# Kernel tuning notes

Hardware: AMD Instinct MI355X
Metric: run time of the kernel (lower is better)

Reference implementation:

```python
"""Hybrid streaming-encoder trunk: DEPTH layers of a Griffin-style gated parallel-branch block.

Each layer:
  h  = x + W_out( sigmoid(gA) * PoolMixer(u_pool) + sigmoid(gB) * DiffAttn(q, k, v) )
       where [u_pool | q | k | v | gA | gB] = RMSNorm(x) @ W_in  (one combined input projection)
  x' = h + SwiGLU(RMSNorm(h))
All token mixers are chunk-causal with CHUNK = 64 frames.

Inputs:  x (BATCH, SEQ, D_MODEL) float32 plus per-layer stacked parameters.
Output:  (BATCH, SEQ, D_MODEL).
"""
import math
import jax, jax.numpy as jnp
from jax import lax
import numpy as np

D_MODEL = 1024
BATCH = 1
SEQ = 16384
DEPTH = 4

CHUNK = 64
QBLK = 128
POOL_WIDTH = D_MODEL
POOL_GROUPS = 4
POOL_GROUP = POOL_WIDTH // POOL_GROUPS
POOL_WINDOWS = (2, 4, 8, 16)
DIFF_QK_DIM = 128
DIFF_V_DIM = 2 * DIFF_QK_DIM
DIFF_HEADS = D_MODEL // DIFF_V_DIM
DIFF_QK_WIDTH = DIFF_HEADS * 2 * DIFF_QK_DIM
DIFF_V_WIDTH = DIFF_HEADS * DIFF_V_DIM
ROT_DIM = DIFF_QK_DIM // 4
ROPE_THETA = 500000.0
N_BRANCHES = 2
IN_WIDTH = POOL_WIDTH + 2 * DIFF_QK_WIDTH + DIFF_V_WIDTH + N_BRANCHES * D_MODEL
FFN_HIDDEN = -(-8 * D_MODEL // (3 * 256)) * 256
NORM_EPS = 1e-6


def rmsnorm(x, g):
    xf = x.astype(jnp.float32)
    y = xf * lax.rsqrt(jnp.mean(xf * xf, axis=-1, keepdims=True) + NORM_EPS)
    return (y * g.astype(jnp.float32)).astype(x.dtype)


def rotary_tables(seq, dtype):
    pos = jnp.arange(seq, dtype=jnp.float32)
    inv_freq = ROPE_THETA ** (-jnp.arange(0, ROT_DIM, 2, dtype=jnp.float32) / ROT_DIM)
    ang = pos[:, None] * inv_freq[None, :]
    return jnp.cos(ang).astype(dtype), jnp.sin(ang).astype(dtype)


def apply_partial_rotary(t, cos, sin):
    half = ROT_DIM // 2
    t1, t2, rest = t[..., :half], t[..., half:ROT_DIM], t[..., ROT_DIM:]
    return jnp.concatenate([t1 * cos - t2 * sin, t2 * cos + t1 * sin, rest], axis=-1)


def pool_mixer(u, w_pool, scale):
    b, s, _ = u.shape
    ug = u.reshape(b, s, POOL_GROUPS, POOL_GROUP)
    t_idx = jnp.arange(s, dtype=jnp.float32)[None, :, None]
    outs = []
    for gi, w in enumerate(POOL_WINDOWS):
        xg = ug[:, :, gi, :].astype(jnp.float32)
        c = jnp.cumsum(xg, axis=1)
        c_shift = jnp.pad(c, ((0, 0), (w, 0), (0, 0)))[:, :s]
        count = jnp.minimum(t_idx + 1.0, float(w))
        outs.append((c - c_shift) / count - xg)
    pooled = jnp.stack(outs, axis=2).astype(u.dtype)
    y = jnp.einsum('bsgc,gcd->bsgd', pooled, w_pool)
    return y.reshape(b, s, POOL_WIDTH) * scale


def diff_attention(q, k, v, lam):
    b, h, _, s, d = q.shape
    nblk = s // QBLK
    chunk_ids = jnp.arange(s) // CHUNK
    qb = q.reshape(b, h, 2, nblk, QBLK, d).transpose(3, 0, 1, 2, 4, 5)
    qc = chunk_ids.reshape(nblk, QBLK)
    scale = DIFF_QK_DIM ** -0.5
    neg = jnp.finfo(jnp.float32).min

    def one_block(args):
        qi, ci = args
        sc = jnp.einsum('bhcqd,bhckd->bhcqk', qi, k).astype(jnp.float32) * scale
        mask = ci[:, None] >= chunk_ids[None, :]
        p = jax.nn.softmax(jnp.where(mask, sc, neg), axis=-1)
        a = p[:, :, 0] - lam * p[:, :, 1]
        return jnp.einsum('bhqk,bhkv->bhqv', a.astype(v.dtype), v)

    out = lax.map(one_block, (qb, qc))
    return out.transpose(1, 2, 0, 3, 4).reshape(b, h, s, DIFF_V_DIM)


def setup_inputs(seed: int = 0) -> dict:
    key = jax.random.key(seed)
    ks = jax.random.split(key, 16)
    f32 = jnp.float32
    nrm = lambda k, shp, std: jax.random.normal(k, shp, f32) * std
    return {
        "x": jax.random.normal(ks[0], (BATCH, SEQ, D_MODEL), f32),
        "norm1_g": 1.0 + nrm(ks[1], (DEPTH, D_MODEL), 0.02),
        "w_in": nrm(ks[2], (DEPTH, D_MODEL, IN_WIDTH), D_MODEL ** -0.5),
        "q_norm_g": 1.0 + nrm(ks[3], (DEPTH, DIFF_QK_DIM), 0.02),
        "k_norm_g": 1.0 + nrm(ks[4], (DEPTH, DIFF_QK_DIM), 0.02),
        "lam_q1": nrm(ks[5], (DEPTH, DIFF_QK_DIM), 0.1),
        "lam_k1": nrm(ks[6], (DEPTH, DIFF_QK_DIM), 0.1),
        "lam_q2": nrm(ks[7], (DEPTH, DIFF_QK_DIM), 0.1),
        "lam_k2": nrm(ks[8], (DEPTH, DIFF_QK_DIM), 0.1),
        "subln_g": 1.0 + nrm(ks[9], (DEPTH, DIFF_V_DIM), 0.02),
        "pool_w": nrm(ks[10], (DEPTH, POOL_GROUPS, POOL_GROUP, POOL_GROUP), POOL_GROUP ** -0.5),
        "pool_scale": 1.0 + nrm(ks[11], (DEPTH, POOL_WIDTH), 0.02),
        "w_out": nrm(ks[12], (DEPTH, D_MODEL, D_MODEL), D_MODEL ** -0.5),
        "norm2_g": 1.0 + nrm(ks[13], (DEPTH, D_MODEL), 0.02),
        "w_ffn_in": nrm(ks[14], (DEPTH, D_MODEL, 2 * FFN_HIDDEN), D_MODEL ** -0.5),
        "w_ffn_out": nrm(ks[15], (DEPTH, FFN_HIDDEN, D_MODEL), FFN_HIDDEN ** -0.5),
    }


def reference(x, norm1_g, w_in, q_norm_g, k_norm_g, lam_q1, lam_k1, lam_q2, lam_k2,
              subln_g, pool_w, pool_scale, w_out, norm2_g, w_ffn_in, w_ffn_out):
    b, s, _ = x.shape
    cos, sin = rotary_tables(s, x.dtype)
    splits = np.cumsum([POOL_WIDTH, DIFF_QK_WIDTH, DIFF_QK_WIDTH, DIFF_V_WIDTH, D_MODEL]).tolist()
    for i in range(DEPTH):
        lam_init = 0.8 - 0.6 * math.exp(-0.3 * i)
        xn = rmsnorm(x, norm1_g[i])
        proj = xn @ w_in[i]
        u_pool, q, k, v, g_a, g_b = jnp.split(proj, splits, axis=-1)
        q = q.reshape(b, s, DIFF_HEADS, 2, DIFF_QK_DIM).transpose(0, 2, 3, 1, 4)
        k = k.reshape(b, s, DIFF_HEADS, 2, DIFF_QK_DIM).transpose(0, 2, 3, 1, 4)
        q = apply_partial_rotary(rmsnorm(q, q_norm_g[i]), cos, sin)
        k = apply_partial_rotary(rmsnorm(k, k_norm_g[i]), cos, sin)
        v = v.reshape(b, s, DIFF_HEADS, DIFF_V_DIM).transpose(0, 2, 1, 3)
        lam = (jnp.exp(jnp.sum(lam_q1[i].astype(jnp.float32) * lam_k1[i].astype(jnp.float32)))
               - jnp.exp(jnp.sum(lam_q2[i].astype(jnp.float32) * lam_k2[i].astype(jnp.float32)))
               + lam_init)
        o = diff_attention(q, k, v, lam)
        o = rmsnorm(o, subln_g[i]) * (1.0 - lam_init)
        attn_out = o.transpose(0, 2, 1, 3).reshape(b, s, DIFF_V_WIDTH)
        pool_out = pool_mixer(u_pool, pool_w[i], pool_scale[i])
        merged = jax.nn.sigmoid(g_a) * pool_out + jax.nn.sigmoid(g_b) * attn_out
        x = x + merged @ w_out[i]
        hn = rmsnorm(x, norm2_g[i])
        gate, up = jnp.split(hn @ w_ffn_in[i], 2, axis=-1)
        x = x + (jax.nn.silu(gate) * up) @ w_ffn_out[i]
    return x
```

## Files before the change

kernel.hip:

```cpp
#include <hip/hip_runtime.h>
#include <hip/hip_cooperative_groups.h>
#include <cstdio>
#include <cstdint>
#include <cmath>
namespace cg = cooperative_groups;

#define LAS __attribute__((address_space(3)))
typedef unsigned short bf16_t;
typedef short bf16x8 __attribute__((ext_vector_type(8)));
typedef float f32x4 __attribute__((ext_vector_type(4)));
typedef float f32x16 __attribute__((ext_vector_type(16)));
typedef unsigned u32x4 __attribute__((ext_vector_type(4)));
typedef unsigned u32x2 __attribute__((ext_vector_type(2)));

constexpr int M = 16384, D = 1024, NIN = 6144, FF = 2816, NFF2 = 5632, DEPTH = 4;
constexpr float NORM_EPS = 1e-6f;
constexpr float QSC = 0.08838834764831845f * 1.4426950408889634f;
constexpr size_t ACT_ELEMS = (size_t)M * D;

constexpr size_t MiB = 1u << 20;
constexpr size_t SZ_WIN = (size_t)NIN * D * 2, SZ_WOUT = (size_t)D * D * 2, SZ_WFF = (size_t)NFF2 * D * 2, SZ_WFO = (size_t)D * FF * 2, SZ_POOL = 4 * 256 * 256 * 2;
constexpr size_t OFF_WIN = 0, OFF_WOUT = OFF_WIN + SZ_WIN, OFF_WFF = OFF_WOUT + SZ_WOUT, OFF_WFO = OFF_WFF + SZ_WFF, OFF_POOL = OFF_WFO + SZ_WFO, LAYER_W = OFF_POOL + SZ_POOL;
static_assert(LAYER_W == 31 * MiB, "weights per layer");
constexpr size_t WS_W = 0;
// ... 65 lines not shown
                if (og + 1u == (tg + 1u) * nx) xb_add(&bar[XB_TOPGEN], 1u);
                else XB_SPIN(xb_ld(&bar[XB_TOPGEN]) == tg, bar);
                __builtin_amdgcn_fence(__ATOMIC_ACQUIRE, "agent");
                xb_add(&bar[XB_XGEN(x)], 1u);
                asm volatile("s_waitcnt vmcnt(0)" ::: "memory");
            } else {
                XB_SPIN(xb_ld(&bar[XB_XGEN(x)]) == gen, bar);
                __builtin_amdgcn_fence(__ATOMIC_ACQUIRE, "agent");
                asm volatile("s_waitcnt vmcnt(0)" ::: "memory");
            }
        }
    }
    __syncthreads();
}
__device__ __forceinline__ float xor32_sum(float v) { auto rr = __builtin_amdgcn_permlane32_swap(__float_as_uint(v), __float_as_uint(v), false, false); return __uint_as_float(rr[0]) + __uint_as_float(rr[1]); }
__device__ __forceinline__ float xor32_get(float v, int hi) { auto rr = __builtin_amdgcn_permlane32_swap(__float_as_uint(v), __float_as_uint(v), false, false); return hi ? __uint_as_float(rr[0]) : __uint_as_float(rr[1]); }
__device__ __forceinline__ float xor16_sum(float v) { return v + __uint_as_float((unsigned)__builtin_amdgcn_ds_swizzle((int)__float_as_uint(v), 0x401F)); }
__device__ __forceinline__ float wave_sum_rl(float v) { float s = 0.f;
#pragma unroll
    for (int i = 0; i < 64; ++i) s += __uint_as_float((unsigned)__builtin_amdgcn_readlane((int)__float_as_uint(v), i));
    return s; }
__device__ __forceinline__ float wave_max_rl(float v) { float s = 0.f;
#pragma unroll
    for (int i = 0; i < 64; ++i) s = fmaxf(s, __uint_as_float((unsigned)__builtin_amdgcn_readlane((int)__float_as_uint(v), i)));
    return s; }
#define LDS_BAR() do { asm volatile("s_waitcnt lgkmcnt(0)" ::: "memory"); __builtin_amdgcn_s_barrier(); asm volatile("" ::: "memory"); } while (0)

namespace pg8 {
constexpr int BM = 256, BK = 64, HALF = 128, HTB = HALF * BK * 2, NXCD = 8, WGM = 8;
__device__ __forceinline__ int lds_byte(int r, int c) { const int st = (r >> 4) * 2 + (c >> 5), rr = r & 15, cc = c & 31, ob = rr * 64 + cc * 2; return st * 1024 + (ob ^ (((ob >> 9) & 1) << 5)); }
__device__ __forceinline__ void stage_rc(int b, int& R, int& C) { const int st = b / 1024, sb = b % 1024, swz = sb ^ (((sb >> 9) & 1) << 5); R = (st >> 1) * 16 + swz / 64; C = (st & 1) * 32 + (swz % 64) / 2; }
__device__ __forceinline__ int perm32(int rho) { const int n = rho >> 4, i = rho & 15; return 8 * (i >> 2) + 4 * n + (i & 3); }

struct Unit { int pm, pn; };
struct Gemm { const bf16_t* A; const bf16_t* Bt; int lda, ldb, K, a_cpn; };

struct StaticOrder {
    int nM, nN, nwg, G, c;
    __device__ void init(int M_, int N_, int G_, int c_) { nM = M_ / BM; nN = N_ / BM; nwg = nM * nN; G = G_; c = c_; }
    __device__ bool next(int i, Unit& u) const {
        const long L = (long)i * G + c; if (L >= nwg) return false;
        int wgid = (int)L; { const int q = nwg / NXCD, r = nwg % NXCD, xcd = wgid % NXCD, off = wgid / NXCD; wgid = (xcd < r ? xcd * (q + 1) : r * (q + 1) + (xcd - r) * q) + off; }
        const int nig = WGM * nN, gid = wgid / nig, fm = gid * WGM, gsz = (nM - fm) < WGM ? (nM - fm) : WGM;
        u.pm = fm + ((wgid % nig) % gsz); u.pn = (wgid % nig) / gsz; return true;
    }
};


struct EpiIn {
    static constexpr bool PERM = true, AFTER_DRAIN = false;
    unsigned char* ws; const float* gq; const float* gk; LAS float* xl;
    __device__ __forceinline__ void operator()(f32x4 (&acc)[2][2][4][2], const Unit& u, int wr, int wc, int fr, int fq, int wid, int lane, int ui) const {
        bf16_t* out0 = (bf16_t*)(ws + WS_ACT); const float* rcos = (const float*)(ws + WS_COS); const float* rsin = (const float*)(ws + WS_SIN);
        const LAS float* rsl = xl + XL_BYTES / 4 + ui * 256;
        const int kind = u.pn >> 2, cb = (u.pn & 3) * 256;
        bf16_t* dst = out0 + (size_t)kind * ACT_ELEMS;
        const int row0 = u.pm * BM + wr * 64 + fr, colw = wc * 32 + 8 * fq;
#pragma unroll
        for (int ai = 0; ai < 2; ++ai)
#pragma unroll
            for (int m = 0; m < 4; ++m) {
                const float rs = rsl[ai * HALF + wr * 64 + m * 16 + fr];
#pragma unroll
                for (int bj = 0; bj < 2; ++bj)
#pragma unroll
                    for (int n = 0; n < 2; ++n) acc[ai][bj][m][n] *= rs;
                if (m & 1) __builtin_amdgcn_sched_barrier(0);
            }
        if (kind == 1 || kind == 2) {
            const float* g = (kind == 1) ? gq : gk;
#pragma unroll
            for (int ai = 0; ai < 2; ++ai)
#pragma unroll
                for (int m = 0; m < 4; ++m)
#pragma unroll
                    for (int bj = 0; bj < 2; ++bj) {
                        const f32x4 a = acc[ai][bj][m][0], b = acc[ai][bj][m][1];
                        float ss = (a[0] * a[0] + a[1] * a[1]) + (a[2] * a[2] + a[3] * a[3]) + (b[0] * b[0] + b[1] * b[1]) + (b[2] * b[2] + b[3] * b[3]);
                        ss = xor32_sum(xor16_sum(ss));
                        if (fq == 0) xl[((ai * HALF + wr * 64 + m * 16 + fr) * 2 + bj) * 4 + wc] = ss;
                    }
            LDS_BAR();
            const f32x4 g0 = *(const f32x4*)(g + colw), g1 = *(const f32x4*)(g + colw + 4);
            const float osc = (kind == 1) ? QSC : 1.0f;
            const float sgn = (fq < 2) ? -1.0f : 1.0f;
#pragma unroll
            for (int ai = 0; ai < 2; ++ai)
#pragma unroll
                for (int m = 0; m < 4; ++m) {
                    const int rt = ai * HALF + wr * 64 + m * 16 + fr, r = u.pm * BM + rt;
                    f32x4 c0, c1, s0, s1;
                    if (wc == 0) { const int j0 = 8 * (fq & 1); c0 = *(const f32x4*)(rcos + (size_t)r * 16 + j0); c1 = *(const f32x4*)(rcos + (size_t)r * 16 + j0 + 4);
                                   s0 = *(const f32x4*)(rsin + (size_t)r * 16 + j0); s1 = *(const f32x4*)(rsin + (size_t)r * 16 + j0 + 4); }
#pragma unroll
                    for (int bj = 0; bj < 2; ++bj) {
                        const f32x4 t4 = *(const LAS f32x4*)(xl + (rt * 2 + bj) * 4);
                        const float rn = __builtin_amdgcn_rsqf(((t4[0] + t4[1]) + (t4[2] + t4[3])) * (1.0f / 128.0f) + NORM_EPS);
                        f32x4 v0 = acc[ai][bj][m][0] * rn * g0, v1 = acc[ai][bj][m][1] * rn * g1;
                        if (wc == 0) {
                            f32x4 p0, p1;
#pragma unroll
                            for (int i = 0; i < 4; ++i) { p0[i] = xor32_get(v0[i], fq >> 1); p1[i] = xor32_get(v1[i], fq >> 1); }
                            v0 = v0 * c0 + (p0 * s0) * sgn; v1 = v1 * c1 + (p1 * s1) * sgn;
                        }
                        v0 *= osc; v1 *= osc;
                        *(u32x4*)(dst + (size_t)r * D + cb + bj * HALF + colw) = pack8(v0, v1);
                    }
                    __builtin_amdgcn_sched_barrier(0);
                }
        } else {
            const bool sg = kind >= 4;
#pragma unroll
            for (int ai = 0; ai < 2; ++ai)
#pragma unroll
                for (int m = 0; m < 4; ++m) {
                    const int r = row0 + ai * HALF + m * 16;
#pragma unroll
                    for (int bj = 0; bj < 2; ++bj) {
                        f32x4 v0 = acc[ai][bj][m][0], v1 = acc[ai][bj][m][1];
                        if (sg) {
#pragma unroll
                            for (int i = 0; i < 4; ++i) { v0[i] = sigmoidf_(v0[i]); v1[i] = sigmoidf_(v1[i]); }
                        }
                        *(u32x4*)(dst + (size_t)r * D + cb + bj * HALF + colw) = pack8(v0, v1);
                    }
                }
        }
    }
};

struct EpiSwiGLU {
    static constexpr bool PERM = true, AFTER_DRAIN = false;
    bf16_t* act; LAS float* xl;
    __device__ __forceinline__ void operator()(f32x4 (&acc)[2][2][4][2], const Unit& u, int wr, int wc, int fr, int fq, int wid, int lane, int ui) const {
        const int row0 = u.pm * BM + wr * 64 + fr, col = u.pn * HALF + wc * 32 + 8 * fq;
#pragma unroll
        for (int ai = 0; ai < 2; ++ai)
#pragma unroll
            for (int m = 0; m < 4; ++m) {
                const int r = row0 + ai * HALF + m * 16;
                const float rs = xl[XL_BYTES / 4 + ui * 256 + ai * HALF + wr * 64 + m * 16 + fr];
                f32x4 o[2];
#pragma unroll
                for (int n = 0; n < 2; ++n) {
                    const f32x4 gt = acc[ai][0][m][n] * rs, up = acc[ai][1][m][n] * rs;
#pragma unroll
                    for (int i = 0; i < 4; ++i) o[n][i] = gt[i] * sigmoidf_(gt[i]) * up[i];
                }
                *(u32x4*)(act + (size_t)r * FF + col) = pack8(o[0], o[1]);
            }
    }
};

struct EpiMerge {
    static constexpr bool PERM = true, AFTER_DRAIN = true;
    const bf16_t* sga; const bf16_t* sgb; const bf16_t* o0; const bf16_t* o1; const float* pscale; const float* subg; bf16_t* merged; float osc; LAS float* xl;
    __device__ __forceinline__ void operator()(f32x4 (&acc)[2][2][4][2], const Unit& u, int wr, int wc, int fr, int fq, int wid, int lane, int ui) const {
        const int row0 = u.pm * BM + wr * 64 + fr;
#pragma unroll
        for (int ai = 0; ai < 2; ++ai)
#pragma unroll
            for (int m = 0; m < 4; ++m) {
                float ss = 0.f;
#pragma unroll
                for (int bj = 0; bj < 2; ++bj) {
                    const size_t off = (size_t)(row0 + ai * HALF + m * 16) * D + u.pn * BM + bj * HALF + wc * 32 + 8 * fq;
                    f32x4 a0, a1, b0, b1; unpack8(*(const u32x4*)(o0 + off), a0, a1); unpack8(*(const u32x4*)(o1 + off), b0, b1);
                    const f32x4 d0 = a0 - b0, d1 = a1 - b1;
                    ss += (d0[0] * d0[0] + d0[1] * d0[1]) + (d0[2] * d0[2] + d0[3] * d0[3]) + (d1[0] * d1[0] + d1[1] * d1[1]) + (d1[2] * d1[2] + d1[3] * d1[3]);
                }
                ss = xor32_sum(xor16_sum(ss));
                if (fq == 0) xl[(ai * HALF + wr * 64 + m * 16 + fr) * 4 + wc] = ss;
            }
        LDS_BAR();
#pragma unroll
        for (int bj = 0; bj < 2; ++bj) {
            const int col = u.pn * BM + bj * HALF + wc * 32 + 8 * fq;
            const f32x4 ps0 = *(const f32x4*)(pscale + col), ps1 = *(const f32x4*)(pscale + col + 4);
            const f32x4 g0 = *(const f32x4*)(subg + (col & 255)), g1 = *(const f32x4*)(subg + (col & 255) + 4);
#pragma unroll
            for (int ai = 0; ai < 2; ++ai)
#pragma unroll
                for (int m = 0; m < 4; ++m) {
                    const int rt = ai * HALF + wr * 64 + m * 16 + fr;
                    const f32x4 t4 = *(const LAS f32x4*)(xl + rt * 4);
                    const float rn = __builtin_amdgcn_rsqf(((t4[0] + t4[1]) + (t4[2] + t4[3])) * (1.0f / 256.0f) + NORM_EPS) * osc;
                    const size_t off = (size_t)(u.pm * BM + rt) * D + col;
                    const u32x4 wa = *(const u32x4*)(sga + off), wb = *(const u32x4*)(sgb + off), w0 = *(const u32x4*)(o0 + off), w1 = *(const u32x4*)(o1 + off);
                    f32x4 a0, a1, b0, b1, x0, x1, y0, y1; unpack8(wa, a0, a1); unpack8(wb, b0, b1); unpack8(w0, x0, x1); unpack8(w1, y0, y1);
// ... 69 lines not shown
#define PG8_STAGE(bufoff, gbase, voff) do { _Pragma("unroll") for (int _i = 0; _i < 2; ++_i) \
        __builtin_amdgcn_global_load_lds((const unsigned*)((const char*)(gbase) + (voff)[_i]), (LAS unsigned*)(lds + (bufoff) + ldsw + _i * 8192), 16, 0, 0); } while (0)
#define PG8_LDA(dst, b, h) do { _Pragma("unroll") for (int m = 0; m < 4; ++m) _Pragma("unroll") for (int k = 0; k < 2; ++k) dst[m][k] = *(const LAS bf16x8*)(lds + PG8_SA(b, h) + aoff + m * 2048 + k * 1024); } while (0)
#define PG8_LDB(dst, b, h) do { _Pragma("unroll") for (int n = 0; n < 2; ++n) _Pragma("unroll") for (int k = 0; k < 2; ++k) dst[n][k] = *(const LAS bf16x8*)(lds + PG8_SB(b, h) + boff + n * 2048 + k * 1024); } while (0)
#define PG8_MMA(ai, bj, At, Bt) do { __builtin_amdgcn_s_setprio(1); _Pragma("unroll") for (int m = 0; m < 4; ++m) _Pragma("unroll") for (int n = 0; n < 2; ++n) _Pragma("unroll") for (int k = 0; k < 2; ++k) \
        acc[ai][bj][m][n] = __builtin_amdgcn_mfma_f32_16x16x32_bf16(Bt[n][k], At[m][k], acc[ai][bj][m][n], 0, 0, 0); __builtin_amdgcn_s_setprio(0); } while (0)
#define PG8_WAIT_V(n) asm volatile("s_waitcnt vmcnt(" #n ")" ::: "memory")
#define PG8_WAIT_L(n) asm volatile("s_waitcnt lgkmcnt(" #n ")" ::: "memory")
#define PG8_BAR __builtin_amdgcn_s_barrier()
#define PG8_SCHED __builtin_amdgcn_sched_barrier(0)
#define PG8_UA(u_) ((const char*)g.A + ((size_t)(u_).pm * BM * g.lda + (size_t)(u_).pn * g.a_cpn) * 2)
#define PG8_UB(u_) ((const char*)g.Bt + (size_t)(u_).pn * BM * g.ldb * 2)
    Unit cur, nxt; int ui = 0;
    (void)S.next(0, cur);
    f32x4 acc[2][2][4][2];
#pragma unroll
    for (int a = 0; a < 2; ++a)
#pragma unroll
        for (int b = 0; b < 2; ++b)
#pragma unroll
            for (int m = 0; m < 4; ++m)
#pragma unroll
                for (int n = 0; n < 2; ++n) acc[a][b][m][n] = (f32x4){0.f, 0.f, 0.f, 0.f};
    bf16x8 At[4][2], B0[2][2], B1[2][2];
    const char* cA = PG8_UA(cur); const char* cB = PG8_UB(cur);
    PG8_STAGE(PG8_SB(0, 0), cB, voffB); PG8_STAGE(PG8_SB(0, 1), cB + hstepB, voffB); PG8_STAGE(PG8_SA(0, 0), cA, voffA); PG8_STAGE(PG8_SA(0, 1), cA + hstepA, voffA);
    if (wr == 1) PG8_BAR;
    PG8_WAIT_V(2); PG8_BAR;
    PG8_STAGE(PG8_SB(1, 0), cB + kstep, voffB); PG8_STAGE(PG8_SA(1, 0), cA + kstep, voffA); PG8_STAGE(PG8_SB(1, 1), cB + hstepB + kstep, voffB);
    PG8_WAIT_V(6); PG8_BAR;
    for (;;) {
        const bool has_next = S.next(ui + 1, nxt);
        const char* nA = has_next ? PG8_UA(nxt) : cA; const char* nB = has_next ? PG8_UB(nxt) : cB;
        for (int t = 0; t < nt; t += 2) {
            const bool last = (t == nt - 2);
            const char* a1 = cA + (size_t)(t + 1) * kstep;
            const char* a2 = last ? nA : cA + (size_t)(t + 2) * kstep; const char* b2 = last ? nB : cB + (size_t)(t + 2) * kstep;
            const char* a3 = a2 + kstep; const char* b3 = b2 + kstep;
            PG8_LDB(B0, 0, 0); PG8_LDB(B1, 0, 1); PG8_SCHED; PG8_LDA(At, 0, 0); PG8_STAGE(PG8_SA(1, 1), a1 + hstepA, voffA);
            PG8_WAIT_V(8); PG8_WAIT_L(0); PG8_BAR; PG8_MMA(0, 0, At, B0); PG8_MMA(0, 1, At, B1); PG8_BAR; PG8_SCHED;
            PG8_LDA(At, 0, 1); PG8_STAGE(PG8_SB(0, 0), b2, voffB); PG8_STAGE(PG8_SB(0, 1), b2 + hstepB, voffB); PG8_STAGE(PG8_SA(0, 0), a2, voffA);
            PG8_WAIT_V(8); PG8_WAIT_L(0); PG8_BAR; PG8_MMA(1, 0, At, B0); PG8_MMA(1, 1, At, B1); PG8_BAR; PG8_SCHED;
            PG8_LDB(B0, 1, 0); PG8_LDB(B1, 1, 1); PG8_SCHED; PG8_LDA(At, 1, 0); PG8_STAGE(PG8_SA(0, 1), a2 + hstepA, voffA);
            PG8_WAIT_V(8); PG8_WAIT_L(0); PG8_BAR; PG8_MMA(0, 0, At, B0); PG8_MMA(0, 1, At, B1); PG8_BAR; PG8_SCHED;
            PG8_LDA(At, 1, 1); PG8_STAGE(PG8_SB(1, 0), b3, voffB); PG8_STAGE(PG8_SB(1, 1), b3 + hstepB, voffB); PG8_STAGE(PG8_SA(1, 0), a3, voffA);
            PG8_WAIT_V(8); PG8_WAIT_L(0); PG8_BAR; PG8_MMA(1, 0, At, B0); PG8_MMA(1, 1, At, B1); PG8_BAR; PG8_SCHED;
        }
        if constexpr (ALIGN_EPI) { if (wr == 0) PG8_BAR; }
        if constexpr (!Epi::AFTER_DRAIN) { E(acc, cur, wr, wc, fr, fq, wid, lane, ui); }
        if (!has_next) break;
#pragma unroll
        for (int a = 0; a < 2; ++a)
#pragma unroll
            for (int b = 0; b < 2; ++b)
#pragma unroll
                for (int m = 0; m < 4; ++m)
#pragma unroll
                    for (int n = 0; n < 2; ++n) acc[a][b][m][n] = (f32x4){0.f, 0.f, 0.f, 0.f};
        cur = nxt; cA = nA; cB = nB; ++ui;
        if constexpr (ALIGN_EPI) { if (wr == 1) PG8_BAR; }
    }
    PG8_WAIT_V(0);
    if constexpr (!ALIGN_EPI) { if (wr == 0) PG8_BAR; }
    PG8_BAR;
    if constexpr (Epi::AFTER_DRAIN) { E(acc, cur, wr, wc, fr, fq, wid, lane, ui); }
#undef PG8_SA
#undef PG8_SB
#undef PG8_STAGE
#undef PG8_LDA
#undef PG8_LDB
#undef PG8_MMA
#undef PG8_WAIT_V
#undef PG8_WAIT_L
#undef PG8_BAR
#undef PG8_SCHED
#undef PG8_UA
#undef PG8_UB
}
}

namespace att {
typedef LAS const char* lds_cptr;
typedef short v4i16_t __attribute__((ext_vector_type(4)));
constexpr int STAGE = 65536, KV = 64;
__device__ __forceinline__ void glds16(const void* gsrc, unsigned lds_dst) { unsigned keep;
    asm volatile("s_mov_b32 %0, m0\n\ts_mov_b32 m0, %2\n\ts_nop 0\n\tglobal_load_lds_dwordx4 %1, off\n\ts_mov_b32 m0, %0" : "=&s"(keep) : "v"(gsrc), "s"(lds_dst) : "memory"); }
__device__ __forceinline__ v4i16_t vtr(lds_cptr p) { return __builtin_amdgcn_ds_read_tr16_b64_v4i16((LAS v4i16_t*)p); }
typedef float f32x2_t __attribute__((ext_vector_type(2))); typedef __bf16 bf16x2_t __attribute__((ext_vector_type(2)));
__device__ __forceinline__ unsigned cvtpk_s(float lo, float hi) { f32x2_t v = {lo, hi}; bf16x2_t b = __builtin_convertvector(v, bf16x2_t); return __builtin_bit_cast(unsigned, b); }
#define ATT_WAIT_BAR() asm volatile("s_waitcnt vmcnt(0) lgkmcnt(0)\n\ts_barrier" ::: "memory")

template <int IDX> __device__ __forceinline__ void dma_piece(unsigned kvo, unsigned vvo, const char* kbn, const char* vbn, unsigned kdn, unsigned vdn) {
    unsigned keep, tv;
    if constexpr (IDX < 4) {
        constexpr int dl = (IDX & 1) * 16 + (IDX >> 1) * 256; const unsigned dst = kdn + (IDX & 1) * 0x400 + (IDX >> 1) * 0x4000;
        asm volatile("s_mov_b32 %0, m0\n\ts_mov_b32 m0, %3\n\tv_add_u32 %1, %4, %2\n\ts_nop 0\n\tglobal_load_lds_dwordx4 %1, %5\n\ts_mov_b32 m0, %0"
                     : "=&s"(keep), "=&v"(tv) : "v"(kvo), "s"(dst), "i"(dl), "s"(kbn) : "memory");
    } else {
        constexpr int dl = (IDX - 4) * 0x8000; const unsigned dst = vdn + (IDX - 4) * 0x400;
        asm volatile("s_mov_b32 %0, m0\n\ts_mov_b32 m0, %3\n\tv_add_u32 %1, %4, %2\n\ts_nop 0\n\tglobal_load_lds_dwordx4 %1, %5\n\ts_mov_b32 m0, %0"
                     : "=&s"(keep), "=&v"(tv) : "v"(vvo), "s"(dst), "i"(dl), "s"(vbn) : "memory");
    }
}
template <bool SHIFT> __device__ __forceinline__ void attn_item(int h, int qb, const bf16_t* Q, const bf16_t* Kt, const bf16_t* V, bf16_t* O, char* shm, float lam, float osc, const float* subg, float cshift, int wv) {
    int tid_ = (wv << 6) | lane_id(); asm volatile("" : "+v"(tid_));
    const int tid = tid_, lane = tid & 63, r32 = lane & 31, hi = lane >> 5;
    const int wid = __builtin_amdgcn_readfirstlane(tid >> 6), comp = wid >> 2, w = wid & 3;
    const int q0 = qb * 128;
    const unsigned lds0 = (unsigned)(uintptr_t)shm;
    const lds_cptr shm3 = (lds_cptr)shm;
    const unsigned kvo = (unsigned)(lane * D + wid * 16) * 2u;
    const unsigned vvo = (unsigned)((lane >> 2) * D + wid * 32 + (lane & 3) * 8) * 2u;
    const char* kbase = (const char*)(Kt + h * 256);
    const char* vbase = (const char*)(V + h * 256);
    const int NT = 2 * qb + 2, NTw = 2 * qb + 1 + (w >> 1);
#define ATT_DMA(t, st) do { const char* kb_ = kbase + (size_t)(t) * (KV * D * 2); const char* vb_ = vbase + (size_t)(t) * (KV * D * 2); \
        const unsigned kd_ = (unsigned)__builtin_amdgcn_readfirstlane(lds0 + (st) + wid * 2048), vd_ = (unsigned)__builtin_amdgcn_readfirstlane(lds0 + (st) + 32768 + wid * 4096); \
        unsigned keep_, tv_; \
        asm volatile("s_nop 4\n\ts_mov_b32 %0, m0\n\ts_mov_b32 m0, %4\n\ts_nop 0\n\t" \
                     "global_load_lds_dwordx4 %2, %6\n\tv_add_u32 %1, 16, %2\n\ts_add_u32 m0, m0, 0x400\n\ts_nop 0\n\t" \
                     "global_load_lds_dwordx4 %1, %6\n\tv_add_u32 %1, 0x100, %2\n\ts_add_u32 m0, m0, 0x3c00\n\ts_nop 0\n\t" \
                     "global_load_lds_dwordx4 %1, %6\n\tv_add_u32 %1, 0x110, %2\n\ts_add_u32 m0, m0, 0x400\n\ts_nop 0\n\t" \
                     "global_load_lds_dwordx4 %1, %6\n\ts_mov_b32 m0, %5\n\ts_nop 0\n\t" \
                     "global_load_lds_dwordx4 %3, %7\n\tv_add_u32 %1, 0x8000, %3\n\ts_add_u32 m0, m0, 0x400\n\ts_nop 0\n\t" \
                     "global_load_lds_dwordx4 %1, %7\n\tv_add_u32 %1, 0x8000, %1\n\ts_add_u32 m0, m0, 0x400\n\ts_nop 0\n\t" \
                     "global_load_lds_dwordx4 %1, %7\n\tv_add_u32 %1, 0x8000, %1\n\ts_add_u32 m0, m0, 0x400\n\ts_nop 0\n\t" \
                     "global_load_lds_dwordx4 %1, %7\n\ts_mov_b32 m0, %0" \
                     : "=&s"(keep_), "=&v"(tv_) : "v"(kvo), "v"(vvo), "s"(kd_), "s"(vd_), "s"(kb_), "s"(vb_) : "memory", "scc"); } while (0)
    ATT_DMA(0, 0);
    bf16x8 qr[8];
    { const bf16_t* qp = Q + (size_t)(q0 + 32 * w + r32) * D + h * 256 + comp * 128 + hi * 8;
#pragma unroll
      for (int ks = 0; ks < 8; ++ks) qr[ks] = *(const bf16x8*)(qp + ks * 16); }
    f32x16 o[8];
#pragma unroll
    for (int d0 = 0; d0 < 8; ++d0) o[d0] = f32x16{};
    float lsum = 0.f;
    const int koff = comp * 16384 + hi * 1024 + r32 * 16;
    const int voff = 32768 + ((r32 >> 4) & 1) * 32 + (r32 & 3) * 8 + (4 * hi + ((r32 & 15) >> 2)) * 64;
#define ATT_SB() __builtin_amdgcn_sched_barrier(0)
    for (int t = 0; t < NT; ++t) {
        const int st = (t & 1) * STAGE;
        ATT_WAIT_BAR();
        const bool has_next = (t + 1 < NT);
        const char* kbn = kbase + (size_t)(t + 1) * (KV * D * 2); const char* vbn = vbase + (size_t)(t + 1) * (KV * D * 2);
        const unsigned kdn = (unsigned)__builtin_amdgcn_readfirstlane(lds0 + (STAGE - st) + wid * 2048), vdn = (unsigned)__builtin_amdgcn_readfirstlane(lds0 + (STAGE - st) + 32768 + wid * 4096);
        if (t >= NTw) { if (has_next) ATT_DMA(t + 1, STAGE - st); }
        if (t < NTw) {
            const lds_cptr kb = shm3 + st + koff;
            const lds_cptr vb = shm3 + st + voff;
#define ATT_KFRAG(i_) (*(const LAS bf16x8*)(kb + ((i_) & 7) * 2048 + ((i_) >> 3) * 512))
#define ATT_VFRAG(dst, j_) do { const v4i16_t lo_ = vtr(vb + ((j_) & 7) * 4096 + ((j_) >> 3) * 1024), hh_ = vtr(vb + ((j_) & 7) * 4096 + ((j_) >> 3) * 1024 + 512); \
        dst = (bf16x8){lo_[0], lo_[1], lo_[2], lo_[3], hh_[0], hh_[1], hh_[2], hh_[3]}; } while (0)
            f32x16 s0, s1;
            u32x4 pw[4];
            bf16x8 kf[3], vf[3];
            float sa = 0.f, sb = 0.f;
            kf[0] = ATT_KFRAG(0); kf[1] = ATT_KFRAG(1);
#pragma unroll
            for (int i = 0; i < 16; ++i) {
                if (i + 2 < 16) kf[(i + 2) % 3] = ATT_KFRAG(i + 2);
                if ((i & 3) == 2) { if (has_next) { switch (i >> 2) {
                    case 0: dma_piece<0>(kvo, vvo, kbn, vbn, kdn, vdn); break; case 1: dma_piece<1>(kvo, vvo, kbn, vbn, kdn, vdn); break;
                    case 2: dma_piece<2>(kvo, vvo, kbn, vbn, kdn, vdn); break; default: dma_piece<3>(kvo, vvo, kbn, vbn, kdn, vdn); break; } } }
                if (i == 14) ATT_VFRAG(vf[0], 0);
                if (i == 15) ATT_VFRAG(vf[1], 1);
// ... 12 lines not shown
#pragma unroll
            for (int j = 0; j < 32; ++j) {
                if (j + 2 < 32) ATT_VFRAG(vf[(j + 2) % 3], j + 2);
                if ((j & 3) == 1 && j < 16) { if (has_next) { switch (4 + (j >> 2)) {
                    case 0: dma_piece<0>(kvo, vvo, kbn, vbn, kdn, vdn); break; case 1: dma_piece<1>(kvo, vvo, kbn, vbn, kdn, vdn); break;
                    case 2: dma_piece<2>(kvo, vvo, kbn, vbn, kdn, vdn); break; case 3: dma_piece<3>(kvo, vvo, kbn, vbn, kdn, vdn); break;
                    case 4: dma_piece<4>(kvo, vvo, kbn, vbn, kdn, vdn); break; case 5: dma_piece<5>(kvo, vvo, kbn, vbn, kdn, vdn); break;
                    case 6: dma_piece<6>(kvo, vvo, kbn, vbn, kdn, vdn); break; default: dma_piece<7>(kvo, vvo, kbn, vbn, kdn, vdn); break; } } }
                o[j & 7] = __builtin_amdgcn_mfma_f32_32x32x16_bf16(vf[j % 3], __builtin_bit_cast(bf16x8, pw[j >> 3]), o[j & 7], 0, 0, 0);
                if (j == 0) { sa += s0[14] + s0[15]; pw[1][3] = cvtpk_s(s0[14], s0[15]); }
                if (j < 16) s1[j] = __builtin_amdgcn_exp2f(SHIFT ? s1[j] - cshift : s1[j]);
                if (j >= 1 && j < 17) sb += s1[j - 1];
                if (j >= 2 && j < 18 && !(j & 1)) pw[2 + ((j - 2) >> 3)][((j - 2) & 7) >> 1] = cvtpk_s(s1[j - 2], s1[j - 1]);
                ATT_SB();
            }
            lsum += sa + sb;
#undef ATT_KFRAG
#undef ATT_VFRAG
        }
    }
#undef ATT_SB
    const float l = xor32_sum(lsum);
    const float inv = 1.0f / l;
    ATT_WAIT_BAR();
    LAS f32x4* X = (LAS f32x4*)shm;
    if (comp == 1) {
        const float sc = inv * lam;
#pragma unroll
        for (int d0 = 0; d0 < 8; ++d0)
#pragma unroll
            for (int r4 = 0; r4 < 4; ++r4)
                { X[(w * 32 + d0 * 4 + r4) * 64 + lane] = (f32x4){o[d0][4 * r4] * sc, o[d0][4 * r4 + 1] * sc, o[d0][4 * r4 + 2] * sc, o[d0][4 * r4 + 3] * sc}; __builtin_amdgcn_sched_barrier(0); }
    }
    ATT_WAIT_BAR();
    if (comp == 0) {
        float ss = 0.f;
#pragma unroll
        for (int d0 = 0; d0 < 8; ++d0)
#pragma unroll
            for (int r4 = 0; r4 < 4; ++r4) {
                const f32x4 x = X[(w * 32 + d0 * 4 + r4) * 64 + lane];
#pragma unroll
                for (int i = 0; i < 4; ++i) { const float dd = o[d0][4 * r4 + i] * inv - x[i]; o[d0][4 * r4 + i] = dd; ss += dd * dd; }
                if (r4 == 3) __builtin_amdgcn_sched_barrier(0);
            }
        ss = xor32_sum(ss);
        const float rstd = __builtin_amdgcn_rsqf(ss * (1.0f / 256.0f) + NORM_EPS) * osc;
        bf16_t* orow = O + (size_t)(q0 + 32 * w + r32) * D + h * 256 + 4 * hi;
#pragma unroll
        for (int d0 = 0; d0 < 8; ++d0)
#pragma unroll
            for (int r4 = 0; r4 < 4; ++r4) {
                const int dv = 32 * d0 + 8 * r4;
                const f32x4 g4 = *(const f32x4*)(subg + dv + 4 * hi);
                u32x2 wv; wv.x = cvt_pk_bf16(o[d0][4 * r4] * rstd * g4[0], o[d0][4 * r4 + 1] * rstd * g4[1]); wv.y = cvt_pk_bf16(o[d0][4 * r4 + 2] * rstd * g4[2], o[d0][4 * r4 + 3] * rstd * g4[3]);
                *(u32x2*)(orow + dv) = wv;
                if (r4 == 3) __builtin_amdgcn_sched_barrier(0);
            }
    }
    ATT_WAIT_BAR();
#undef ATT_DMA
}

template <int IDX> __device__ __forceinline__ void dma_piece2(unsigned kvo, unsigned vvo, const char* kbn, const char* vbn, unsigned kdn, unsigned vdn) {
    unsigned keep, tv;
    if constexpr (IDX < 2) {
        constexpr int dl = IDX * 16; const unsigned dst = kdn + IDX * 0x400;
        asm volatile("s_mov_b32 %0, m0\n\ts_mov_b32 m0, %3\n\tv_add_u32 %1, %4, %2\n\ts_nop 0\n\tglobal_load_lds_dwordx4 %1, %5\n\ts_mov_b32 m0, %0"
                     : "=&s"(keep), "=&v"(tv) : "v"(kvo), "s"(dst), "i"(dl), "s"(kbn) : "memory");
    } else {
        constexpr int dl = (IDX - 2) * 0x8000; const unsigned dst = vdn + (IDX - 2) * 0x400;
        asm volatile("s_mov_b32 %0, m0\n\ts_mov_b32 m0, %3\n\tv_add_u32 %1, %4, %2\n\ts_nop 0\n\tglobal_load_lds_dwordx4 %1, %5\n\ts_mov_b32 m0, %0"
                     : "=&s"(keep), "=&v"(tv) : "v"(vvo), "s"(dst), "i"(dl), "s"(vbn) : "memory");
    }
}
template <bool SHIFT, bool LATE> __device__ __forceinline__ void attn_item2(int h, int comp, int qb, const bf16_t* Q, const bf16_t* Kt, const bf16_t* V, bf16_t* O, char* shm, float oscale, float cshift, int wv) {
    constexpr int STG = 49152, VOFF = 16384;
    int tid_ = (wv << 6) | lane_id(); asm volatile("" : "+v"(tid_));
    const int tid = tid_, lane = tid & 63, r32 = lane & 31, hi = lane >> 5;
    const int wid = __builtin_amdgcn_readfirstlane(tid >> 6);
    const int q0 = qb * 256;
    const unsigned lds0 = (unsigned)(uintptr_t)shm;
    const lds_cptr shm3 = (lds_cptr)shm;
    const unsigned kvo = (unsigned)(lane * D + wid * 16) * 2u;
    const unsigned vvo = (unsigned)((lane >> 2) * D + wid * 32 + (lane & 3) * 8) * 2u;
    const char* kbase = (const char*)(Kt + h * 256 + comp * 128);
    const char* vbase = (const char*)(V + h * 256);
    const int NT = 4 * qb + 4, NTw = 4 * qb + 1 + (wv >> 1);
    {
        const unsigned kd0 = (unsigned)__builtin_amdgcn_readfirstlane(lds0 + wid * 2048), vd0 = (unsigned)__builtin_amdgcn_readfirstlane(lds0 + VOFF + wid * 4096);
        dma_piece2<0>(kvo, vvo, kbase, vbase, kd0, vd0); dma_piece2<1>(kvo, vvo, kbase, vbase, kd0, vd0); dma_piece2<2>(kvo, vvo, kbase, vbase, kd0, vd0);
        dma_piece2<3>(kvo, vvo, kbase, vbase, kd0, vd0); dma_piece2<4>(kvo, vvo, kbase, vbase, kd0, vd0); dma_piece2<5>(kvo, vvo, kbase, vbase, kd0, vd0);
    }
    bf16x8 qr[8];
    { const bf16_t* qp = Q + (size_t)(q0 + 32 * wid + r32) * D + h * 256 + comp * 128 + hi * 8;
#pragma unroll
      for (int ks = 0; ks < 8; ++ks) qr[ks] = *(const bf16x8*)(qp + ks * 16); }
    f32x16 o[8];
#pragma unroll
    for (int d0 = 0; d0 < 8; ++d0) o[d0] = f32x16{};
    float lsum = 0.f;
    const int koff = hi * 1024 + r32 * 16;
    const int voff = VOFF + ((r32 >> 4) & 1) * 32 + (r32 & 3) * 8 + (4 * hi + ((r32 & 15) >> 2)) * 64;
#define ATT_SB() __builtin_amdgcn_sched_barrier(0)
#define ATT_KFRAG(i_) (*(const LAS bf16x8*)(kb + ((i_) & 7) * 2048 + ((i_) >> 3) * 512))
#define ATT_VFRAG(dst, vb_, j_) do { const v4i16_t lo_ = vtr((vb_) + ((j_) & 7) * 4096 + ((j_) >> 3) * 1024), hh_ = vtr((vb_) + ((j_) & 7) * 4096 + ((j_) >> 3) * 1024 + 512); \
        dst = (bf16x8){lo_[0], lo_[1], lo_[2], lo_[3], hh_[0], hh_[1], hh_[2], hh_[3]}; } while (0)
#define ATT_P2(ix) dma_piece2<ix>(kvo, vvo, kbn, vbn, kdn, vdn)
#define ATT_QK_PVA(PRE) do { \
            const lds_cptr kb = shm3 + st + koff; const lds_cptr vb = shm3 + st + voff; \
            f32x16 s0, s1; float sa = 0.f, sb = 0.f; bf16x8 kf[3]; \
            kf[0] = ATT_KFRAG(0); kf[1] = ATT_KFRAG(1); \
            _Pragma("unroll") for (int i = 0; i < 16; ++i) { \
                if (i + 2 < 16) kf[(i + 2) % 3] = ATT_KFRAG(i + 2); \
                if (i == 14) ATT_VFRAG(vf[0], vb, 0); \
                if (i == 15) ATT_VFRAG(vf[1], vb, 1); \
                if (i < 8) { \
                    if (i == 0) s0 = __builtin_amdgcn_mfma_f32_32x32x16_bf16(kf[0], qr[0], f32x16{}, 0, 0, 0); \
                    else s0 = __builtin_amdgcn_mfma_f32_32x32x16_bf16(kf[i % 3], qr[i], s0, 0, 0, 0); \
                } else { \
                    const int ks = i - 8; \
                    if (ks == 0) s1 = __builtin_amdgcn_mfma_f32_32x32x16_bf16(kf[i % 3], qr[0], f32x16{}, 0, 0, 0); \
                    else s1 = __builtin_amdgcn_mfma_f32_32x32x16_bf16(kf[i % 3], qr[ks], s1, 0, 0, 0); \
                    s0[2 * ks] = __builtin_amdgcn_exp2f(SHIFT ? s0[2 * ks] - cshift : s0[2 * ks]); s0[2 * ks + 1] = __builtin_amdgcn_exp2f(SHIFT ? s0[2 * ks + 1] - cshift : s0[2 * ks + 1]); \
                    if (ks >= 1) { sa += s0[2 * ks - 2] + s0[2 * ks - 1]; pw[(ks - 1) >> 2][(ks - 1) & 3] = cvtpk_s(s0[2 * ks - 2], s0[2 * ks - 1]); } \
                } \
                ATT_SB(); \
            } \
            _Pragma("unroll") for (int j = 0; j < 16; ++j) { \
                if (j + 2 < 16 || (PRE)) ATT_VFRAG(vf[(j + 2) % 3], vb, j + 2); \
                if (j == 1) { if (has_next) ATT_P2(0); } \
                if (j == 3) { if (has_next) ATT_P2(1); } \
                if (j == 6) { if (has_next) ATT_P2(2); } \
                if (j == 8) { if (has_next) ATT_P2(3); } \
                if (j == 11) { if (has_next) ATT_P2(4); } \
                if (j == 13) { if (has_next) ATT_P2(5); } \
                o[j & 7] = __builtin_amdgcn_mfma_f32_32x32x16_bf16(vf[j % 3], __builtin_bit_cast(bf16x8, pw[j >> 3]), o[j & 7], 0, 0, 0); \
                if (j == 0) { sa += s0[14] + s0[15]; pw[1][3] = cvtpk_s(s0[14], s0[15]); } \
                s1[j] = __builtin_amdgcn_exp2f(SHIFT ? s1[j] - cshift : s1[j]); \
                if (j >= 1) sb += s1[j - 1]; \
                if (j >= 2 && !(j & 1)) pw[2 + ((j - 2) >> 3)][((j - 2) & 7) >> 1] = cvtpk_s(s1[j - 2], s1[j - 1]); \
                ATT_SB(); \
            } \
            sb += s1[15]; pw[3][3] = cvtpk_s(s1[14], s1[15]); \
            lsum += sa + sb; \
            ATT_SB(); \
        } while (0)
#define ATT_PVB(vb_, PRO) do { \
            if (PRO) { ATT_VFRAG(vf[16 % 3], (vb_), 16); ATT_VFRAG(vf[17 % 3], (vb_), 17); } \
            __builtin_amdgcn_s_setprio(1);        \
            _Pragma("unroll") for (int j = 16; j < 32; ++j) { \
                if (j + 2 < 32) ATT_VFRAG(vf[(j + 2) % 3], (vb_), j + 2); \
                o[j & 7] = __builtin_amdgcn_mfma_f32_32x32x16_bf16(vf[j % 3], __builtin_bit_cast(bf16x8, pw[j >> 3]), o[j & 7], 0, 0, 0); \
                ATT_SB(); \
            } \
            __builtin_amdgcn_s_setprio(0); \
        } while (0)
    u32x4 pw[4];
    bf16x8 vf[3];
    constexpr bool late = LATE;
    int st = 0, stp = 2 * STG, stn = STG;
    for (int t = 0; t < NT; ++t) {
        ATT_WAIT_BAR();
        const bool has_next = (t + 1 < NT);
        const char* kbn = kbase + (size_t)(t + 1) * (KV * D * 2); const char* vbn = vbase + (size_t)(t + 1) * (KV * D * 2);
        const unsigned kdn = (unsigned)__builtin_amdgcn_readfirstlane(lds0 + stn + wid * 2048), vdn = (unsigned)__builtin_amdgcn_readfirstlane(lds0 + stn + VOFF + wid * 4096);
        if (late) { if (t >= 1 && t - 1 < NTw) ATT_PVB(shm3 + stp + voff, true); }
        if (t < NTw) ATT_QK_PVA(false);
        else if (has_next) { ATT_P2(0); ATT_P2(1); ATT_P2(2); ATT_P2(3); ATT_P2(4); ATT_P2(5); }
        if (!late) { if (t < NTw) ATT_PVB(shm3 + st + voff, true); }
        stp = st; st = stn; stn = (stn == 2 * STG) ? 0 : stn + STG;
    }
    if (late) { if (NT - 1 < NTw) ATT_PVB(shm3 + stp + voff, true); }
#undef ATT_SB
#undef ATT_KFRAG
#undef ATT_VFRAG
#undef ATT_P2
#undef ATT_QK_PVA
#undef ATT_PVB
    const float sc = oscale / xor32_sum(lsum);
    ATT_WAIT_BAR();
    LAS unsigned char* stg = (LAS unsigned char*)shm + wid * 16896;
#pragma unroll
    for (int d0 = 0; d0 < 8; ++d0)
#pragma unroll
        for (int r4 = 0; r4 < 4; ++r4) {
            const int dv = 32 * d0 + 8 * r4 + 4 * hi;
            u32x2 wv2; wv2.x = cvt_pk_bf16(o[d0][4 * r4] * sc, o[d0][4 * r4 + 1] * sc); wv2.y = cvt_pk_bf16(o[d0][4 * r4 + 2] * sc, o[d0][4 * r4 + 3] * sc);
            *(LAS u32x2*)(stg + r32 * 528 + dv * 2) = wv2;
            if (r4 == 3) __builtin_amdgcn_sched_barrier(0);
        }
    asm volatile("s_waitcnt lgkmcnt(0)" ::: "memory");
    bf16_t* obase = O + (size_t)(q0 + 32 * wid) * D + h * 256 + (lane & 31) * 8;
#pragma unroll
    for (int i = 0; i < 16; ++i) {
        const int row = 2 * i + (lane >> 5);
        const u32x4 v = *(const LAS u32x4*)(stg + row * 528 + (lane & 31) * 16);
        *(u32x4*)(obase + (size_t)row * D) = v;
    }
    ATT_WAIT_BAR();
}
}

struct Args { const float* in[16]; float* out; unsigned char* ws; float invf[16]; };

__device__ __forceinline__ float wave_sum(float v) {
#pragma unroll
    for (int o = 1; o < 64; o <<= 1) v += __shfl_xor(v, o);
    return v;
}
__device__ __forceinline__ float wave_max(float v) {
#pragma unroll
    for (int o = 1; o < 64; o <<= 1) v = fmaxf(v, __shfl_xor(v, o));
    return v;
}
__device__ __forceinline__ unsigned f2bf(float f) { unsigned u = __builtin_bit_cast(unsigned, f); return (u + 0x7fffu + ((u >> 16) & 1u)) >> 16; }
__device__ __forceinline__ unsigned pk2(float lo, float hi) { return f2bf(lo) | (f2bf(hi) << 16); }

__device__ __forceinline__ void p0_transpose_item(const float* W, int K, int N, bf16_t* WT, int dest_row0, const float* gk, LAS float* scr, int k0, int n0, int lane) {
    float wv_[32];
    const float* wp = W + (size_t)(k0 + (lane >> 5)) * N + n0 + (lane & 31);
#pragma unroll
    for (int i = 0; i < 32; ++i) wv_[i] = wp[(size_t)(2 * i) * N];
    if (gk) {
#pragma unroll
        for (int i = 0; i < 32; ++i) wv_[i] *= gk[k0 + 2 * i + (lane >> 5)];
    }
#pragma unroll
    for (int i = 0; i < 32; ++i) scr[(2 * i + (lane >> 5)) * 33 + (lane & 31)] = wv_[i];
    asm volatile("s_waitcnt lgkmcnt(0)" ::: "memory");
    const int c = lane & 7;
#pragma unroll
    for (int j = 0; j < 4; ++j) { const int n = (lane >> 3) + 8 * j; const LAS float* s = scr + (8 * c) * 33 + n;
        u32x4 o; o.x = cvt_pk_bf16(s[0 * 33], s[1 * 33]); o.y = cvt_pk_bf16(s[2 * 33], s[3 * 33]); o.z = cvt_pk_bf16(s[4 * 33], s[5 * 33]); o.w = cvt_pk_bf16(s[6 * 33], s[7 * 33]);
        *(u32x4*)(WT + (size_t)(dest_row0 + n) * K + k0 + 8 * c) = o; }
    asm volatile("s_waitcnt lgkmcnt(0)" ::: "memory");
}

__device__ __forceinline__ void sincos_d(float angf, float& sn, float& cs) {
    const double a = (double)angf;
    const double n = rint(a * 0.63661977236758134308);
    double r = fma(-n, 1.57079632679489655800, a); r = fma(-n, 6.12323399573676603587e-17, r);
    const int q = ((int)n) & 3;
    const double r2 = r * r;
    const double sp = r * (1.0 + r2 * (-1.0 / 6 + r2 * (1.0 / 120 + r2 * (-1.0 / 5040 + r2 * (1.0 / 362880 + r2 * (-1.0 / 39916800 + r2 * (1.0 / 6227020800.0)))))));
    const double cp = 1.0 + r2 * (-0.5 + r2 * (1.0 / 24 + r2 * (-1.0 / 720 + r2 * (1.0 / 40320 + r2 * (-1.0 / 3628800 + r2 * (1.0 / 479001600.0 + r2 * (-1.0 / 87178291200.0)))))));
    const double s_ = (q == 0) ? sp : (q == 1) ? cp : (q == 2) ? -sp : -cp;
    const double c_ = (q == 0) ? cp : (q == 1) ? -sp : (q == 2) ? -cp : sp;
    sn = (float)s_; cs = (float)c_;
}

__device__ __forceinline__ void pooled_tile(const bf16_t* up, bf16_t* pooled, int pm, int g, int tid) {
    asm volatile("" : "+v"(tid));
    const int col = 256 * g + 8 * (tid & 31), wdw = 2 << g, t0 = 256 * pm + 16 * (tid >> 5);
    f32x4 sA = {0.f, 0.f, 0.f, 0.f}, sB = {0.f, 0.f, 0.f, 0.f};
    for (int i = 1; i <= wdw; ++i) { const int t = t0 - i; if (t >= 0) { f32x4 a, b; unpack8(*(const u32x4*)(up + (size_t)t * D + col), a, b); sA += a; sB += b; } }
#pragma unroll 4
// ... 184 lines not shown
```

Before: 5.578 ms.

## Quantize Q/K to int8 and use int8 MFMA for attention scores

The projection epilogue now quantizes normalized, rotated Q and K to int8 with fixed scales instead of storing bf16. The attention kernel loads half as many K bytes per tile, issues fewer DMA pieces, and computes QK^T with i32 32x32x32 int8 MFMAs, dequantizing inside the exp2. This halves K/Q bandwidth and the score MFMA count, at the cost of quantization error and clipping of large values.

```diff
diff --git a/kernel.hip b/kernel.hip
--- a/kernel.hip
+++ b/kernel.hip
@@ -171,7 +171,7 @@
                     }
             LDS_BAR();
             const f32x4 g0 = *(const f32x4*)(g + colw), g1 = *(const f32x4*)(g + colw + 4);
-            const float osc = (kind == 1) ? QSC : 1.0f;
+            const float osc = (kind == 1) ? QSC : 1.0f, a8 = (kind == 1) ? 256.0f : 32.0f;
             const float sgn = (fq < 2) ? -1.0f : 1.0f;
 #pragma unroll
             for (int ai = 0; ai < 2; ++ai)
@@ -193,7 +193,13 @@
                             v0 = v0 * c0 + (p0 * s0) * sgn; v1 = v1 * c1 + (p1 * s1) * sgn;
                         }
                         v0 *= osc; v1 *= osc;
-                        *(u32x4*)(dst + (size_t)r * D + cb + bj * HALF + colw) = pack8(v0, v1);
+                        unsigned wq[2];
+#pragma unroll
+                        for (int hh = 0; hh < 2; ++hh) { const f32x4 vv = hh ? v1 : v0; unsigned w = 0;
+#pragma unroll
+                            for (int i = 0; i < 4; ++i) { const int iv = (int)__builtin_rintf(fminf(fmaxf(vv[i] * a8, -127.0f), 127.0f)); w |= ((unsigned)iv & 255u) << (8 * i); }
+                            wq[hh] = w; }
+                        *(u32x2*)((unsigned char*)dst + (size_t)r * D + cb + bj * HALF + colw) = (u32x2){wq[0], wq[1]};
                     }
                     __builtin_amdgcn_sched_barrier(0);
                 }
@@ -429,6 +435,8 @@
 namespace att {
 typedef LAS const char* lds_cptr;
 typedef short v4i16_t __attribute__((ext_vector_type(4)));
+typedef int v4i32_t __attribute__((ext_vector_type(4)));
+typedef int i32x16_t __attribute__((ext_vector_type(16)));
 constexpr int STAGE = 65536, KV = 64;
 __device__ __forceinline__ void glds16(const void* gsrc, unsigned lds_dst) { unsigned keep;
     asm volatile("s_mov_b32 %0, m0\n\ts_mov_b32 m0, %2\n\ts_nop 0\n\tglobal_load_lds_dwordx4 %1, off\n\ts_mov_b32 m0, %0" : "=&s"(keep) : "v"(gsrc), "s"(lds_dst) : "memory"); }
@@ -607,20 +615,20 @@
     const int q0 = qb * 256;
     const unsigned lds0 = (unsigned)(uintptr_t)shm;
     const lds_cptr shm3 = (lds_cptr)shm;
-    const unsigned kvo = (unsigned)(lane * D + wid * 16) * 2u;
+    const unsigned kvo = (unsigned)(lane * D + wid * 16);
     const unsigned vvo = (unsigned)((lane >> 2) * D + wid * 32 + (lane & 3) * 8) * 2u;
-    const char* kbase = (const char*)(Kt + h * 256 + comp * 128);
+    const char* kbase = (const char*)Kt + h * 256 + comp * 128;
     const char* vbase = (const char*)(V + h * 256);
     const int NT = 4 * qb + 4, NTw = 4 * qb + 1 + (wv >> 1);
     {
-        const unsigned kd0 = (unsigned)__builtin_amdgcn_readfirstlane(lds0 + wid * 2048), vd0 = (unsigned)__builtin_amdgcn_readfirstlane(lds0 + VOFF + wid * 4096);
-        dma_piece2<0>(kvo, vvo, kbase, vbase, kd0, vd0); dma_piece2<1>(kvo, vvo, kbase, vbase, kd0, vd0); dma_piece2<2>(kvo, vvo, kbase, vbase, kd0, vd0);
+        const unsigned kd0 = (unsigned)__builtin_amdgcn_readfirstlane(lds0 + wid * 1024), vd0 = (unsigned)__builtin_amdgcn_readfirstlane(lds0 + VOFF + wid * 4096);
+        dma_piece2<0>(kvo, vvo, kbase, vbase, kd0, vd0); dma_piece2<2>(kvo, vvo, kbase, vbase, kd0, vd0);
         dma_piece2<3>(kvo, vvo, kbase, vbase, kd0, vd0); dma_piece2<4>(kvo, vvo, kbase, vbase, kd0, vd0); dma_piece2<5>(kvo, vvo, kbase, vbase, kd0, vd0);
     }
-    bf16x8 qr[8];
-    { const bf16_t* qp = Q + (size_t)(q0 + 32 * wid + r32) * D + h * 256 + comp * 128 + hi * 8;
-#pragma unroll
-      for (int ks = 0; ks < 8; ++ks) qr[ks] = *(const bf16x8*)(qp + ks * 16); }
+    v4i32_t qr[4];
+    { const unsigned char* qp = (const unsigned char*)Q + (size_t)(q0 + 32 * wid + r32) * D + h * 256 + comp * 128 + hi * 16;
+#pragma unroll
+      for (int ks = 0; ks < 4; ++ks) qr[ks] = *(const v4i32_t*)(qp + ks * 32); }
     f32x16 o[8];
 #pragma unroll
     for (int d0 = 0; d0 < 8; ++d0) o[d0] = f32x16{};
@@ -628,41 +636,42 @@
     const int koff = hi * 1024 + r32 * 16;
     const int voff = VOFF + ((r32 >> 4) & 1) * 32 + (r32 & 3) * 8 + (4 * hi + ((r32 & 15) >> 2)) * 64;
 #define ATT_SB() __builtin_amdgcn_sched_barrier(0)
-#define ATT_KFRAG(i_) (*(const LAS bf16x8*)(kb + ((i_) & 7) * 2048 + ((i_) >> 3) * 512))
+#define ATT_EXPI(ia_) __builtin_amdgcn_exp2f(SHIFT ? __builtin_fmaf((float)(ia_), 1.0f / 8192.0f, -cshift) : (float)(ia_) * (1.0f / 8192.0f))
+#define ATT_KFRAG(i_) (*(const LAS v4i32_t*)(kb + ((i_) & 3) * 2048 + ((i_) >> 2) * 512))
 #define ATT_VFRAG(dst, vb_, j_) do { const v4i16_t lo_ = vtr((vb_) + ((j_) & 7) * 4096 + ((j_) >> 3) * 1024), hh_ = vtr((vb_) + ((j_) & 7) * 4096 + ((j_) >> 3) * 1024 + 512); \
         dst = (bf16x8){lo_[0], lo_[1], lo_[2], lo_[3], hh_[0], hh_[1], hh_[2], hh_[3]}; } while (0)
 #define ATT_P2(ix) dma_piece2<ix>(kvo, vvo, kbn, vbn, kdn, vdn)
 #define ATT_QK_PVA(PRE) do { \
             const lds_cptr kb = shm3 + st + koff; const lds_cptr vb = shm3 + st + voff; \
-            f32x16 s0, s1; float sa = 0.f, sb = 0.f; bf16x8 kf[3]; \
+            f32x16 s0, s1; i32x16_t ia0, ia1; float sa = 0.f, sb = 0.f; v4i32_t kf[3]; \
             kf[0] = ATT_KFRAG(0); kf[1] = ATT_KFRAG(1); \
-            _Pragma("unroll") for (int i = 0; i < 16; ++i) { \
-                if (i + 2 < 16) kf[(i + 2) % 3] = ATT_KFRAG(i + 2); \
-                if (i == 14) ATT_VFRAG(vf[0], vb, 0); \
-                if (i == 15) ATT_VFRAG(vf[1], vb, 1); \
-                if (i < 8) { \
-                    if (i == 0) s0 = __builtin_amdgcn_mfma_f32_32x32x16_bf16(kf[0], qr[0], f32x16{}, 0, 0, 0); \
-                    else s0 = __builtin_amdgcn_mfma_f32_32x32x16_bf16(kf[i % 3], qr[i], s0, 0, 0, 0); \
+            _Pragma("unroll") for (int i = 0; i < 8; ++i) { \
+                if (i + 2 < 8) kf[(i + 2) % 3] = ATT_KFRAG(i + 2); \
+                if (i == 6) ATT_VFRAG(vf[0], vb, 0); \
+                if (i == 7) ATT_VFRAG(vf[1], vb, 1); \
+                if (i < 4) { \
+                    if (i == 0) ia0 = __builtin_amdgcn_mfma_i32_32x32x32_i8(kf[0], qr[0], i32x16_t{}, 0, 0, 0); \
+                    else ia0 = __builtin_amdgcn_mfma_i32_32x32x32_i8(kf[i % 3], qr[i], ia0, 0, 0, 0); \
                 } else { \
-                    const int ks = i - 8; \
-                    if (ks == 0) s1 = __builtin_amdgcn_mfma_f32_32x32x16_bf16(kf[i % 3], qr[0], f32x16{}, 0, 0, 0); \
-                    else s1 = __builtin_amdgcn_mfma_f32_32x32x16_bf16(kf[i % 3], qr[ks], s1, 0, 0, 0); \
-                    s0[2 * ks] = __builtin_amdgcn_exp2f(SHIFT ? s0[2 * ks] - cshift : s0[2 * ks]); s0[2 * ks + 1] = __builtin_amdgcn_exp2f(SHIFT ? s0[2 * ks + 1] - cshift : s0[2 * ks + 1]); \
-                    if (ks >= 1) { sa += s0[2 * ks - 2] + s0[2 * ks - 1]; pw[(ks - 1) >> 2][(ks - 1) & 3] = cvtpk_s(s0[2 * ks - 2], s0[2 * ks - 1]); } \
+                    const int ks = i - 4; \
+                    if (ks == 0) ia1 = __builtin_amdgcn_mfma_i32_32x32x32_i8(kf[i % 3], qr[0], i32x16_t{}, 0, 0, 0); \
+                    else ia1 = __builtin_amdgcn_mfma_i32_32x32x32_i8(kf[i % 3], qr[ks], ia1, 0, 0, 0); \
+                    _Pragma("unroll") for (int e = 0; e < 4; ++e) s0[4 * ks + e] = ATT_EXPI(ia0[4 * ks + e]); \
+                    if (ks >= 1) { sa += (s0[4 * ks - 4] + s0[4 * ks - 3]) + (s0[4 * ks - 2] + s0[4 * ks - 1]); \
+                        pw[(2 * ks - 2) >> 2][(2 * ks - 2) & 3] = cvtpk_s(s0[4 * ks - 4], s0[4 * ks - 3]); pw[(2 * ks - 1) >> 2][(2 * ks - 1) & 3] = cvtpk_s(s0[4 * ks - 2], s0[4 * ks - 1]); } \
                 } \
                 ATT_SB(); \
             } \
             _Pragma("unroll") for (int j = 0; j < 16; ++j) { \
                 if (j + 2 < 16 || (PRE)) ATT_VFRAG(vf[(j + 2) % 3], vb, j + 2); \
                 if (j == 1) { if (has_next) ATT_P2(0); } \
-                if (j == 3) { if (has_next) ATT_P2(1); } \
-                if (j == 6) { if (has_next) ATT_P2(2); } \
-                if (j == 8) { if (has_next) ATT_P2(3); } \
-                if (j == 11) { if (has_next) ATT_P2(4); } \
+                if (j == 4) { if (has_next) ATT_P2(2); } \
+                if (j == 7) { if (has_next) ATT_P2(3); } \
+                if (j == 10) { if (has_next) ATT_P2(4); } \
                 if (j == 13) { if (has_next) ATT_P2(5); } \
                 o[j & 7] = __builtin_amdgcn_mfma_f32_32x32x16_bf16(vf[j % 3], __builtin_bit_cast(bf16x8, pw[j >> 3]), o[j & 7], 0, 0, 0); \
-                if (j == 0) { sa += s0[14] + s0[15]; pw[1][3] = cvtpk_s(s0[14], s0[15]); } \
-                s1[j] = __builtin_amdgcn_exp2f(SHIFT ? s1[j] - cshift : s1[j]); \
+                if (j == 0) { sa += (s0[12] + s0[13]) + (s0[14] + s0[15]); pw[1][2] = cvtpk_s(s0[12], s0[13]); pw[1][3] = cvtpk_s(s0[14], s0[15]); } \
+                s1[j] = ATT_EXPI(ia1[j]); \
                 if (j >= 1) sb += s1[j - 1]; \
                 if (j >= 2 && !(j & 1)) pw[2 + ((j - 2) >> 3)][((j - 2) & 7) >> 1] = cvtpk_s(s1[j - 2], s1[j - 1]); \
                 ATT_SB(); \
@@ -688,16 +697,17 @@
     for (int t = 0; t < NT; ++t) {
         ATT_WAIT_BAR();
         const bool has_next = (t + 1 < NT);
-        const char* kbn = kbase + (size_t)(t + 1) * (KV * D * 2); const char* vbn = vbase + (size_t)(t + 1) * (KV * D * 2);
-        const unsigned kdn = (unsigned)__builtin_amdgcn_readfirstlane(lds0 + stn + wid * 2048), vdn = (unsigned)__builtin_amdgcn_readfirstlane(lds0 + stn + VOFF + wid * 4096);
+        const char* kbn = kbase + (size_t)(t + 1) * (KV * D); const char* vbn = vbase + (size_t)(t + 1) * (KV * D * 2);
+        const unsigned kdn = (unsigned)__builtin_amdgcn_readfirstlane(lds0 + stn + wid * 1024), vdn = (unsigned)__builtin_amdgcn_readfirstlane(lds0 + stn + VOFF + wid * 4096);
         if (late) { if (t >= 1 && t - 1 < NTw) ATT_PVB(shm3 + stp + voff, true); }
         if (t < NTw) ATT_QK_PVA(false);
-        else if (has_next) { ATT_P2(0); ATT_P2(1); ATT_P2(2); ATT_P2(3); ATT_P2(4); ATT_P2(5); }
+        else if (has_next) { ATT_P2(0); ATT_P2(2); ATT_P2(3); ATT_P2(4); ATT_P2(5); }
         if (!late) { if (t < NTw) ATT_PVB(shm3 + st + voff, true); }
         stp = st; st = stn; stn = (stn == 2 * STG) ? 0 : stn + STG;
     }
     if (late) { if (NT - 1 < NTw) ATT_PVB(shm3 + stp + voff, true); }
 #undef ATT_SB
+#undef ATT_EXPI
 #undef ATT_KFRAG
 #undef ATT_VFRAG
 #undef ATT_P2
```

Measured after the change: 5.274 ms. 5.5% less time.
